# Kernel tuning notes

Measured on AMD Instinct MI355X. Metric: run time of the kernel, lower is better.

Reference implementation:

```python
"""Hybrid decoder block: adaLN-conditioned macaron SwiGLU FFNs around a parallel, gate-merged pair of token mixers (chunkwise multi-scale retention and differential attention with ALiBi), followed by a final RMSNorm.

Inputs:  x (BATCH, SEQ, D_MODEL) float32, c (BATCH, D_MODEL) float32 conditioning vector, plus per-layer parameters stacked on a leading DEPTH axis.
Output:  (BATCH, SEQ, D_MODEL).
"""
import math
import jax, jax.numpy as jnp
from jax import lax

D_MODEL = 1024
BATCH = 8
SEQ = 2048
DEPTH = 1

RET_HEADS = 4
RET_QK_DIM = D_MODEL // RET_HEADS
RET_V_DIM = 2 * RET_QK_DIM
RET_CHUNK = 128
DIFF_HEAD_DIM = 64
DIFF_HEADS = D_MODEL // (2 * DIFF_HEAD_DIM)
DIFF_V_DIM = 2 * DIFF_HEAD_DIM
Q_BLOCK = 128
D_FF = 2816
N_BRANCH = 2
N_SUB = 3
N_MOD = 3
EPS = 1e-6

RET_QK_W = RET_HEADS * RET_QK_DIM
RET_V_W = RET_HEADS * RET_V_DIM
DIFF_QK_W = DIFF_HEADS * 2 * DIFF_HEAD_DIM
DIFF_V_W = DIFF_HEADS * DIFF_V_DIM
GATE_W = N_BRANCH * D_MODEL
IN_W = 2 * RET_QK_W + 2 * RET_V_W + 2 * DIFF_QK_W + DIFF_V_W + GATE_W
SPLIT_POINTS = (
    RET_QK_W,
    2 * RET_QK_W,
    2 * RET_QK_W + RET_V_W,
    2 * RET_QK_W + 2 * RET_V_W,
    2 * RET_QK_W + 2 * RET_V_W + DIFF_QK_W,
    2 * RET_QK_W + 2 * RET_V_W + 2 * DIFF_QK_W,
    2 * RET_QK_W + 2 * RET_V_W + 2 * DIFF_QK_W + DIFF_V_W,
)


def lambda_init(layer_idx):
    return 0.8 - 0.6 * math.exp(-0.3 * layer_idx)


def rmsnorm(x, g):
    xf = x.astype(jnp.float32)
    y = xf * lax.rsqrt(jnp.mean(xf * xf, axis=-1, keepdims=True) + EPS)
    return (y * g.astype(jnp.float32)).astype(x.dtype)


def modulate(x, g, shift, scale):
    return rmsnorm(x, g) * (1 + scale[:, None, :]) + shift[:, None, :]


def swiglu(h, w_in, w_out):
    a, b = jnp.split(h @ w_in, 2, axis=-1)
    return (jax.nn.silu(a) * b) @ w_out


def retention_chunkwise(q, k, v):
    """Causal multi-scale retention, chunkwise-recurrent form.
    q, k: (B, S, H, dk); v: (B, S, H, dv), float32. Returns (B, S, H, dv)."""
    B, S, H, dk = q.shape
    dv = v.shape[-1]
    C = RET_CHUNK
    N = S // C
    log_g = jnp.log1p(-jnp.exp2(-5.0 - jnp.arange(H, dtype=jnp.float32)))
    pos = jnp.arange(C, dtype=jnp.float32)
    rel = pos[:, None] - pos[None, :]
    decay_intra = jnp.where(rel[None] >= 0,
                            jnp.exp(jnp.maximum(rel, 0.0)[None] * log_g[:, None, None]),
                            0.0)
    xi = jnp.exp((pos + 1.0)[None, :] * log_g[:, None])[..., None]
    zeta = jnp.exp((C - 1.0 - pos)[None, :] * log_g[:, None])[..., None]
    g_chunk = jnp.exp(C * log_g)[:, None, None]

    def to_chunks(t):
        return t.reshape(B, N, C, H, t.shape[-1]).transpose(1, 0, 3, 2, 4)

    def step(R, inp):
        qc, kc, vc = inp
        intra = jnp.einsum('bhcd,bhsd->bhcs', qc, kc) * decay_intra
        o = (jnp.einsum('bhcs,bhse->bhce', intra, vc)
             + jnp.einsum('bhcd,bhde->bhce', qc, R) * xi)
        R = R * g_chunk + jnp.einsum('bhsd,bhse->bhde', kc * zeta, vc)
        return R, o

    R0 = jnp.zeros((B, H, dk, dv), jnp.float32)
    _, o = lax.scan(step, R0, (to_chunks(q), to_chunks(k), to_chunks(v)))
    return o.transpose(1, 0, 3, 2, 4).reshape(B, S, H, dv)


def diff_attention(q, k, v, lam):
    """Causal differential attention with ALiBi, swept over 128-query blocks.
    q, k: (B, H, 2, S, dh) float32; v: (B, H, S, dv) float32. Returns (B, S, H, dv)."""
    B, H, _, S, dh = q.shape
    dv = v.shape[-1]
    nb = S // Q_BLOCK
    scale = dh ** -0.5
    slopes = jnp.exp2(-8.0 * (jnp.arange(H, dtype=jnp.float32) + 1.0) / H)
    kpos = jnp.arange(S)

    def block(i):
        start = i * Q_BLOCK
        qb = lax.dynamic_slice_in_dim(q, start, Q_BLOCK, axis=3)
        qpos = start + jnp.arange(Q_BLOCK)
        dist = (qpos[:, None] - kpos[None, :]).astype(jnp.float32)
        bias = -slopes[:, None, None] * dist
        s = jnp.einsum('bhmqd,bhmkd->bhmqk', qb, k) * scale + bias[None, :, None]
        s = jnp.where(dist >= 0, s, -jnp.inf)
        p = jax.nn.softmax(s, axis=-1)
        a = p[:, :, 0] - lam * p[:, :, 1]
        return jnp.einsum('bhqk,bhkd->bhqd', a, v)

    o = lax.map(block, jnp.arange(nb))
    return o.transpose(1, 0, 3, 2, 4).reshape(B, S, H, dv)


def setup_inputs(seed: int = 0) -> dict:
    key = jax.random.key(seed)
    ks = jax.random.split(key, 18)
    L, D, F = DEPTH, D_MODEL, D_FF
    nrm = lambda k, shape, fan_in: jax.random.normal(k, shape, jnp.float32) * fan_in ** -0.5
    return {
        "x": jax.random.normal(ks[0], (BATCH, SEQ, D), jnp.float32),
        "c": jax.random.normal(ks[1], (BATCH, D), jnp.float32),
        "w_cond": nrm(ks[2], (L, D, N_SUB * N_MOD * D), D),
        "b_cond": 0.01 * jax.random.normal(ks[3], (L, N_SUB * N_MOD * D), jnp.float32),
        "g_norm": 1.0 + 0.02 * jax.random.normal(ks[4], (L, N_SUB, D), jnp.float32),
        "w_ffn1_in": nrm(ks[5], (L, D, 2 * F), D),
        "w_ffn1_out": nrm(ks[6], (L, F, D), F),
        "w_in": nrm(ks[7], (L, D, IN_W), D),
        "w_ret_out": nrm(ks[8], (L, RET_V_W, D), RET_V_W),
        "diff_lambda": 0.1 * jax.random.normal(ks[9], (L, 4, DIFF_HEAD_DIM), jnp.float32),
        "diff_subln": 1.0 + 0.02 * jax.random.normal(ks[10], (L, DIFF_V_DIM), jnp.float32),
        "w_diff_out": nrm(ks[11], (L, DIFF_V_W, D), DIFF_V_W),
        "w_out": nrm(ks[12], (L, D, D), D),
        "w_ffn2_in": nrm(ks[13], (L, D, 2 * F), D),
        "w_ffn2_out": nrm(ks[14], (L, F, D), F),
        "g_final": 1.0 + 0.02 * jax.random.normal(ks[15], (D,), jnp.float32),
    }


def reference(x, c, w_cond, b_cond, g_norm, w_ffn1_in, w_ffn1_out, w_in, w_ret_out,
              diff_lambda, diff_subln, w_diff_out, w_out, w_ffn2_in, w_ffn2_out, g_final):
    B, S, D = x.shape
    c_act = jax.nn.silu(c)
    for l in range(DEPTH):
        mod = (c_act @ w_cond[l] + b_cond[l]).reshape(B, N_SUB, N_MOD, D)

        h = modulate(x, g_norm[l, 0], mod[:, 0, 0], mod[:, 0, 1])
        x = x + 0.5 * mod[:, 0, 2][:, None, :] * swiglu(h, w_ffn1_in[l], w_ffn1_out[l])

        h = modulate(x, g_norm[l, 1], mod[:, 1, 0], mod[:, 1, 1])
        rq, rk, rv, rg, dq, dk_, dv_, gates = jnp.split(h @ w_in[l], SPLIT_POINTS, axis=-1)

        f32 = jnp.float32
        rq = rq.reshape(B, S, RET_HEADS, RET_QK_DIM).astype(f32)
        rk = rk.reshape(B, S, RET_HEADS, RET_QK_DIM).astype(f32) * RET_QK_DIM ** -0.5
        rv = rv.reshape(B, S, RET_HEADS, RET_V_DIM).astype(f32)
        ro = retention_chunkwise(rq, rk, rv)
        mu = jnp.mean(ro, axis=-1, keepdims=True)
        var = jnp.mean(jnp.square(ro - mu), axis=-1, keepdims=True)
        ro = ((ro - mu) * lax.rsqrt(var + EPS)).reshape(B, S, RET_V_W).astype(x.dtype)
        y_ret = (jax.nn.silu(rg) * ro) @ w_ret_out[l]

        lam_init = lambda_init(l)
        lp = diff_lambda[l].astype(f32)
        lam = jnp.exp(jnp.sum(lp[0] * lp[1])) - jnp.exp(jnp.sum(lp[2] * lp[3])) + lam_init
        dq = dq.reshape(B, S, DIFF_HEADS, 2, DIFF_HEAD_DIM).transpose(0, 2, 3, 1, 4).astype(f32)
        dk_ = dk_.reshape(B, S, DIFF_HEADS, 2, DIFF_HEAD_DIM).transpose(0, 2, 3, 1, 4).astype(f32)
        dv_ = dv_.reshape(B, S, DIFF_HEADS, DIFF_V_DIM).transpose(0, 2, 1, 3).astype(f32)
        do = diff_attention(dq, dk_, dv_, lam)
        do = rmsnorm(do, diff_subln[l]) * (1.0 - lam_init)
        y_diff = do.reshape(B, S, DIFF_V_W).astype(x.dtype) @ w_diff_out[l]

        gates = jax.nn.sigmoid(gates.reshape(B, S, N_BRANCH, D))
        y = gates[:, :, 0] * y_ret + gates[:, :, 1] * y_diff
        x = x + mod[:, 1, 2][:, None, :] * (y @ w_out[l])

        h = modulate(x, g_norm[l, 2], mod[:, 2, 0], mod[:, 2, 1])
        x = x + 0.5 * mod[:, 2, 2][:, None, :] * swiglu(h, w_ffn2_in[l], w_ffn2_out[l])

    return rmsnorm(x, g_final)
```

## Files before the change

kernel.hip:

```cpp
#include <hip/hip_runtime.h>
#include <hip/hip_cooperative_groups.h>
#include <cstdio>
#include <cstdint>
namespace cg = cooperative_groups;

#define LAS __attribute__((address_space(3)))
#define DI __device__ __forceinline__
typedef unsigned short bf16_t;
typedef short bf16x8 __attribute__((ext_vector_type(8)));
typedef float f32x4 __attribute__((ext_vector_type(4)));
typedef float f32x16 __attribute__((ext_vector_type(16)));
typedef unsigned u32x4 __attribute__((ext_vector_type(4)));
typedef unsigned u32x2 __attribute__((ext_vector_type(2)));
typedef short s16x4 __attribute__((ext_vector_type(4)));

constexpr int D = 1024, SEQ = 2048, NB = 8, M = NB * SEQ, FF = 2816, INW = 11264, NMOD = 9216;
constexpr int GB = 4, MG = GB * SEQ;
constexpr int C_RQ = 0, C_RK = 1024, C_RV = 2048, C_RG = 4096, C_DQ = 6144, C_DK = 7168, C_DV = 8192, C_GT = 9216;
constexpr float EPS = 1e-6f;
constexpr size_t MiB = 1u << 20;
constexpr size_t WS_CTL = 0, WS_MOD = 4096, WS_W1I = 1 * MiB, WS_W1O = 12 * MiB, WS_WIN = 18 * MiB, WS_WRO = 40 * MiB, WS_WDO = 44 * MiB, WS_WO = 46 * MiB,
                 WS_H = 48 * MiB, WS_BIG = 80 * MiB, WS_END = 256 * MiB;
constexpr int LDS_BYTES = 131072 + 256;

DI unsigned cvt_pk_bf16(float lo, float hi) { unsigned r; asm volatile("v_cvt_pk_bf16_f32 %0, %1, %2" : "=v"(r) : "v"(lo), "v"(hi)); return r; }
DI float bf_lo(unsigned w) { return __uint_as_float(w << 16); }
DI float bf_hi(unsigned w) { return __uint_as_float(w & 0xffff0000u); }
DI float sigmoidf_(float x) { return __builtin_amdgcn_rcpf(1.f + __expf(-x)); }
DI float siluf_(float x) { return x * sigmoidf_(x); }
DI int olane() { int l = __builtin_amdgcn_mbcnt_hi(~0u, __builtin_amdgcn_mbcnt_lo(~0u, 0u)); asm volatile("" : "+v"(l)); return l; }
DI float wave_sum(float v) {
    int l = __builtin_amdgcn_mbcnt_hi(~0u, __builtin_amdgcn_mbcnt_lo(~0u, 0u)); asm volatile("" : "+v"(l));
#pragma unroll
    for (int o = 1; o < 64; o <<= 1) v += __uint_as_float(__builtin_amdgcn_ds_bpermute((l ^ o) << 2, __float_as_uint(v)));
    return v;
}
DI float xhalf_sum(float v) { auto rr = __builtin_amdgcn_permlane32_swap(__float_as_uint(v), __float_as_uint(v), false, false); return __uint_as_float(rr[0]) + __uint_as_float(rr[1]); }
DI float xhalf_max(float v) { auto rr = __builtin_amdgcn_permlane32_swap(__float_as_uint(v), __float_as_uint(v), false, false); return fmaxf(__uint_as_float(rr[0]), __uint_as_float(rr[1])); }

namespace pg8 {
constexpr int BM = 256, BK = 64, HALF = 128, HTB = HALF * BK * 2, STAGE_BYTES = 8 * HTB, NXCD = 8, WGM = 8;
__host__ __device__ __forceinline__ int lds_byte(int r, int c) { const int st = (r >> 4) * 2 + (c >> 5), rr = r & 15, cc = c & 31, ob = rr * 64 + cc * 2; return st * 1024 + (ob ^ (((ob >> 9) & 1) << 5)); }
__host__ __device__ __forceinline__ void stage_rc(int b, int& R, int& C) { const int st = b / 1024, sb = b % 1024, swz = sb ^ (((sb >> 9) & 1) << 5); R = (st >> 1) * 16 + swz / 64; C = (st & 1) * 32 + (swz % 64) / 2; }
__host__ __device__ __forceinline__ int perm32(int rho) { const int n = rho >> 4, i = rho & 15; return 8 * (i >> 2) + 4 * n + (i & 3); }

struct Unit { int pm, pn; };
struct Gemm { const bf16_t* A; const bf16_t* Bt; int M, N, K, lda, ldb; };

struct StaticOrder {
    int nM, nN, nwg, G, c;
    __host__ __device__ void init(int M_, int N_, int G_, int c_) { nM = M_ / BM; nN = N_ / BM; nwg = nM * nN; G = G_; c = c_; }
    __host__ __device__ bool next(int i, Unit& u) const {
        const long L = (long)i * G + c; if (L >= nwg) return false;
        int wgid = (int)L; { const int q = nwg / NXCD, r = nwg % NXCD, xcd = wgid % NXCD, off = wgid / NXCD; wgid = (xcd < r ? xcd * (q + 1) : r * (q + 1) + (xcd - r) * q) + off; }
        const int nig = WGM * nN, gid = wgid / nig, fm = gid * WGM, gsz = (nM - fm) < WGM ? (nM - fm) : WGM;
        u.pm = fm + ((wgid % nig) % gsz); u.pn = (wgid % nig) / gsz; return true;
    }
};


struct EpiSwiglu {
    static constexpr bool PERM = true;
    bf16_t* U; int ldc;
    DI void operator()(const f32x4 (&acc)[2][2][4][2], const Unit& u, int wr, int wc, int fr, int fq) const {
        const int row0 = u.pm * BM + wr * 64 + fr, col0 = u.pn * 128 + wc * 32 + 8 * fq;
#pragma unroll
        for (int ai = 0; ai < 2; ++ai)
#pragma unroll
            for (int m = 0; m < 4; ++m) {
                bf16_t* rowp = U + (size_t)(row0 + ai * HALF + m * 16) * ldc + col0;
                const f32x4 a0 = acc[ai][0][m][0], a1 = acc[ai][0][m][1], b0 = acc[ai][1][m][0], b1 = acc[ai][1][m][1];
                float v[8];
#pragma unroll
                for (int i = 0; i < 4; ++i) { v[i] = siluf_(a0[i]) * b0[i]; v[4 + i] = siluf_(a1[i]) * b1[i]; }
                u32x4 w; w.x = cvt_pk_bf16(v[0], v[1]); w.y = cvt_pk_bf16(v[2], v[3]); w.z = cvt_pk_bf16(v[4], v[5]); w.w = cvt_pk_bf16(v[6], v[7]);
                *(u32x4*)rowp = w;
            }
    }
};
struct EpiResid {
    static constexpr bool PERM = false;
    const float* base; float* out; const float* gate; float coef; int b0;
    DI void operator()(const f32x4 (&acc)[2][2][4][2], const Unit& u, int wr, int wc, int fr, int fq) const {
        const int row0 = u.pm * BM + wr * 64 + fr, col0 = u.pn * BM + wc * 32 + 4 * fq;
        const float* gp = gate + (size_t)(b0 + (u.pm >> 3)) * NMOD + col0;
        f32x4 gv[2][2];
#pragma unroll
        for (int bj = 0; bj < 2; ++bj)
#pragma unroll
            for (int n = 0; n < 2; ++n) gv[bj][n] = *(const f32x4*)(gp + bj * HALF + n * 16) * coef;
#pragma unroll
        for (int ai = 0; ai < 2; ++ai)
#pragma unroll
            for (int m = 0; m < 4; ++m) {
                const size_t off = (size_t)(row0 + ai * HALF + m * 16) * D + col0;
#pragma unroll
                for (int bj = 0; bj < 2; ++bj)
#pragma unroll
                    for (int n = 0; n < 2; ++n) { const f32x4 x = *(const f32x4*)(base + off + bj * HALF + n * 16); *(f32x4*)(out + off + bj * HALF + n * 16) = x + gv[bj][n] * acc[ai][bj][m][n]; }
            }
    }
};
struct EpiProj {
    static constexpr bool PERM = true;
    bf16_t* P;
    DI void operator()(const f32x4 (&acc)[2][2][4][2], const Unit& u, int wr, int wc, int fr, int fq) const {
        const int row0 = u.pm * BM + wr * 64 + fr, col0 = u.pn * BM + wc * 32 + 8 * fq;
        const int t = u.pn >> 2; const int act = (t == 1) ? 1 : ((t == 4 || t == 5) ? 2 : ((t >= 9) ? 3 : 0));
#pragma unroll
        for (int ai = 0; ai < 2; ++ai)
#pragma unroll
            for (int m = 0; m < 4; ++m) {
                bf16_t* rowp = P + (size_t)(row0 + ai * HALF + m * 16) * INW + col0;
#pragma unroll
                for (int bj = 0; bj < 2; ++bj) {
                    f32x4 v0 = acc[ai][bj][m][0], v1 = acc[ai][bj][m][1];
                    if (act == 1) { v0 = v0 * 0.0625f; v1 = v1 * 0.0625f; }
                    else if (act == 2) {
#pragma unroll
                        for (int i = 0; i < 4; ++i) { v0[i] = siluf_(v0[i]); v1[i] = siluf_(v1[i]); } }
                    else if (act == 3) {
#pragma unroll
                        for (int i = 0; i < 4; ++i) { v0[i] = sigmoidf_(v0[i]); v1[i] = sigmoidf_(v1[i]); } }
                    u32x4 w; w.x = cvt_pk_bf16(v0[0], v0[1]); w.y = cvt_pk_bf16(v0[2], v0[3]); w.z = cvt_pk_bf16(v1[0], v1[1]); w.w = cvt_pk_bf16(v1[2], v1[3]);
                    *(u32x4*)(rowp + bj * HALF) = w;
                }
            }
    }
};
struct EpiY {
    static constexpr bool PERM = true;
    bf16_t* P; int gcol; int add;
    DI void operator()(const f32x4 (&acc)[2][2][4][2], const Unit& u, int wr, int wc, int fr, int fq) const {
        const int row0 = u.pm * BM + wr * 64 + fr, col0 = u.pn * BM + wc * 32 + 8 * fq;
#pragma unroll
        for (int ai = 0; ai < 2; ++ai)
#pragma unroll
            for (int m = 0; m < 4; ++m) {
                bf16_t* rowp = P + (size_t)(row0 + ai * HALF + m * 16) * INW + col0;
#pragma unroll
                for (int bj = 0; bj < 2; ++bj) {
                    const f32x4 v0 = acc[ai][bj][m][0], v1 = acc[ai][bj][m][1];
                    const u32x4 g = *(const u32x4*)(rowp + gcol + bj * HALF);
                    float o[8];
                    o[0] = bf_lo(g.x) * v0[0]; o[1] = bf_hi(g.x) * v0[1]; o[2] = bf_lo(g.y) * v0[2]; o[3] = bf_hi(g.y) * v0[3];
                    o[4] = bf_lo(g.z) * v1[0]; o[5] = bf_hi(g.z) * v1[1]; o[6] = bf_lo(g.w) * v1[2]; o[7] = bf_hi(g.w) * v1[3];
                    if (add) { const u32x4 y = *(const u32x4*)(rowp + bj * HALF);
                        o[0] += bf_lo(y.x); o[1] += bf_hi(y.x); o[2] += bf_lo(y.y); o[3] += bf_hi(y.y); o[4] += bf_lo(y.z); o[5] += bf_hi(y.z); o[6] += bf_lo(y.w); o[7] += bf_hi(y.w); }
                    u32x4 w; w.x = cvt_pk_bf16(o[0], o[1]); w.y = cvt_pk_bf16(o[2], o[3]); w.z = cvt_pk_bf16(o[4], o[5]); w.w = cvt_pk_bf16(o[6], o[7]);
                    *(u32x4*)(rowp + bj * HALF) = w;
                }
            }
    }
};

template <class Epi, class Sched>
DI void gemm_phase(LAS unsigned char* lds, const Gemm g, const Sched& S, const Epi& E, const int wid) {
    const int lane = olane(), tid = wid * 64 + lane, wr = wid >> 2, wc = wid & 3, fr = lane & 15, fq = lane >> 4;
    const int K = g.K, nt = K / BK;
    unsigned voffA[2], voffB[2];
#pragma unroll
    for (int i = 0; i < 2; ++i) { int R, C; stage_rc(tid * 16 + i * 8192, R, C); const int Rb = Epi::PERM ? ((R & ~31) + perm32(R & 31)) : R;
        voffA[i] = (unsigned)(R * g.lda + C) * 2u; voffB[i] = (unsigned)(Rb * g.ldb + C) * 2u; }
    const size_t kstep = (size_t)(BK * 2);
    const size_t hsA = (size_t)HALF * g.lda * 2, hsB = (size_t)HALF * g.ldb * 2;
    const size_t tsA = 2 * hsA, tsB = 2 * hsB;
    const unsigned ldsw = (unsigned)wid * 1024u;
    const int aoff = lds_byte(wr * 64 + fr, fq * 8), boff = lds_byte(wc * 32 + fr, fq * 8);
#define PG8_SA(b, h) (((b) * 2 + (h)) * HTB)
#define PG8_SB(b, h) ((4 + (b) * 2 + (h)) * HTB)
#define PG8_STAGE(bufoff, gbase, voff) do { _Pragma("unroll") for (int _i = 0; _i < 2; ++_i) \
        __builtin_amdgcn_global_load_lds((const unsigned*)((const char*)(gbase) + (voff)[_i]), (LAS unsigned*)(lds + (bufoff) + ldsw + _i * 8192), 16, 0, 0); } while (0)
#define PG8_LDA(dst, b, h) do { _Pragma("unroll") for (int m = 0; m < 4; ++m) _Pragma("unroll") for (int k = 0; k < 2; ++k) dst[m][k] = *(const LAS bf16x8*)(lds + PG8_SA(b, h) + aoff + m * 2048 + k * 1024); } while (0)
#define PG8_LDB(dst, b, h) do { _Pragma("unroll") for (int n = 0; n < 2; ++n) _Pragma("unroll") for (int k = 0; k < 2; ++k) dst[n][k] = *(const LAS bf16x8*)(lds + PG8_SB(b, h) + boff + n * 2048 + k * 1024); } while (0)
#define PG8_MMA(ai, bj, At, Bt) do { __builtin_amdgcn_s_setprio(1); _Pragma("unroll") for (int m = 0; m < 4; ++m) _Pragma("unroll") for (int n = 0; n < 2; ++n) _Pragma("unroll") for (int k = 0; k < 2; ++k) \
        acc[ai][bj][m][n] = __builtin_amdgcn_mfma_f32_16x16x32_bf16(Bt[n][k], At[m][k], acc[ai][bj][m][n], 0, 0, 0); __builtin_amdgcn_s_setprio(0); } while (0)
#define PG8_WAIT_V(n) asm volatile("s_waitcnt vmcnt(" #n ")" ::: "memory")
#define PG8_WAIT_L(n) asm volatile("s_waitcnt lgkmcnt(" #n ")" ::: "memory")
#define PG8_BAR __builtin_amdgcn_s_barrier()
#define PG8_SCHED __builtin_amdgcn_sched_barrier(0)
    Unit cur, nxt; int ui = 0;
    if (!S.next(0, cur)) return;
    f32x4 acc[2][2][4][2];
#pragma unroll
    for (int a = 0; a < 2; ++a)
#pragma unroll
        for (int b = 0; b < 2; ++b)
#pragma unroll
            for (int m = 0; m < 4; ++m)
#pragma unroll
                for (int n = 0; n < 2; ++n) acc[a][b][m][n] = (f32x4){0.f, 0.f, 0.f, 0.f};
    bf16x8 At[4][2], B0[2][2], B1[2][2];
    const char* cA = (const char*)g.A + (size_t)cur.pm * tsA; const char* cB = (const char*)g.Bt + (size_t)cur.pn * tsB;
    PG8_STAGE(PG8_SB(0, 0), cB, voffB); PG8_STAGE(PG8_SB(0, 1), cB + hsB, voffB); PG8_STAGE(PG8_SA(0, 0), cA, voffA); PG8_STAGE(PG8_SA(0, 1), cA + hsA, voffA);
    if (wr == 1) PG8_BAR;
    PG8_WAIT_V(2); PG8_BAR;
    PG8_STAGE(PG8_SB(1, 0), cB + kstep, voffB); PG8_STAGE(PG8_SA(1, 0), cA + kstep, voffA); PG8_STAGE(PG8_SB(1, 1), cB + hsB + kstep, voffB);
    PG8_WAIT_V(6); PG8_BAR;
    for (;;) {
        const bool has_next = S.next(ui + 1, nxt);
        const char* nA = has_next ? (const char*)g.A + (size_t)nxt.pm * tsA : cA; const char* nB = has_next ? (const char*)g.Bt + (size_t)nxt.pn * tsB : cB;
        for (int t = 0; t < nt; t += 2) {
            const bool last = (t == nt - 2);
            const char* a1 = cA + (size_t)(t + 1) * kstep;
            const char* a2 = last ? nA : cA + (size_t)(t + 2) * kstep; const char* b2 = last ? nB : cB + (size_t)(t + 2) * kstep;
            const char* a3 = a2 + kstep; const char* b3 = b2 + kstep;
            PG8_LDB(B0, 0, 0); PG8_LDB(B1, 0, 1); PG8_SCHED; PG8_LDA(At, 0, 0); PG8_STAGE(PG8_SA(1, 1), a1 + hsA, voffA);
            PG8_WAIT_V(8); PG8_WAIT_L(0); PG8_BAR; PG8_MMA(0, 0, At, B0); PG8_MMA(0, 1, At, B1); PG8_BAR; PG8_SCHED;
            PG8_LDA(At, 0, 1); PG8_STAGE(PG8_SB(0, 0), b2, voffB); PG8_STAGE(PG8_SB(0, 1), b2 + hsB, voffB); PG8_STAGE(PG8_SA(0, 0), a2, voffA);
            PG8_WAIT_V(8); PG8_WAIT_L(0); PG8_BAR; PG8_MMA(1, 0, At, B0); PG8_MMA(1, 1, At, B1); PG8_BAR; PG8_SCHED;
            PG8_LDB(B0, 1, 0); PG8_LDB(B1, 1, 1); PG8_SCHED; PG8_LDA(At, 1, 0); PG8_STAGE(PG8_SA(0, 1), a2 + hsA, voffA);
            PG8_WAIT_V(8); PG8_WAIT_L(0); PG8_BAR; PG8_MMA(0, 0, At, B0); PG8_MMA(0, 1, At, B1); PG8_BAR; PG8_SCHED;
            PG8_LDA(At, 1, 1); PG8_STAGE(PG8_SB(1, 0), b3, voffB); PG8_STAGE(PG8_SB(1, 1), b3 + hsB, voffB); PG8_STAGE(PG8_SA(1, 0), a3, voffA);
            PG8_WAIT_V(8); PG8_WAIT_L(0); PG8_BAR; PG8_MMA(1, 0, At, B0); PG8_MMA(1, 1, At, B1); PG8_BAR; PG8_SCHED;
        }
        if (wr == 0) PG8_BAR;
        E(acc, cur, wr, wc, fr, fq);
        if (!has_next) break;
#pragma unroll
        for (int a = 0; a < 2; ++a)
#pragma unroll
            for (int b = 0; b < 2; ++b)
#pragma unroll
                for (int m = 0; m < 4; ++m)
#pragma unroll
                    for (int n = 0; n < 2; ++n) acc[a][b][m][n] = (f32x4){0.f, 0.f, 0.f, 0.f};
        cur = nxt; cA = nA; cB = nB; ++ui;
        if (wr == 1) PG8_BAR;
    }
    PG8_WAIT_V(0);
    PG8_BAR;
#undef PG8_SA
#undef PG8_SB
#undef PG8_STAGE
#undef PG8_LDA
#undef PG8_LDB
#undef PG8_MMA
#undef PG8_WAIT_V
#undef PG8_WAIT_L
#undef PG8_BAR
#undef PG8_SCHED
}
}

namespace att {
typedef short v4i16_t __attribute__((ext_vector_type(4)));
DI int fsw(int row) { return ((row & 3) << 2) | ((row >> 2) & 3); }
DI s16x4 vtr(LAS const unsigned char* p) { return __builtin_bit_cast(s16x4, __builtin_amdgcn_ds_read_tr16_b64_v4i16((LAS v4i16_t*)p)); }
DI void dma16(const void* g, LAS unsigned char* l) { __builtin_amdgcn_global_load_lds((const unsigned*)g, (LAS unsigned*)l, 16, 0, 0); }
#define MFMA32(a, b, c) __builtin_amdgcn_mfma_f32_32x32x16_bf16((a), (b), (c), 0, 0, 0)
DI bf16x8 pack8(const f32x16& x, int s8) {
    u32x4 p; p.x = cvt_pk_bf16(x[s8 + 0], x[s8 + 1]); p.y = cvt_pk_bf16(x[s8 + 2], x[s8 + 3]); p.z = cvt_pk_bf16(x[s8 + 4], x[s8 + 5]); p.w = cvt_pk_bf16(x[s8 + 6], x[s8 + 7]);
    return __builtin_bit_cast(bf16x8, p);
}
#define WAITV0() asm volatile("s_waitcnt vmcnt(0)" ::: "memory")

DI void diff_unit(LAS unsigned char* lds, bf16_t* P, int b, int head, int qb, float lam, const float* subln, const int wid) {
    const int lane = olane(), r = lane & 31, h = lane >> 5;
    const int mp = wid >> 2, qg = wid & 3, q0 = 128 * qb + 32 * qg, iq = q0 + r;
    bf16_t* rowb = P + (size_t)b * SEQ * INW;
    bf16x8 qf[4];
    { const bf16_t* qp = rowb + (size_t)iq * INW + C_DQ + head * 128 + mp * 64 + 8 * h;
#pragma unroll
      for (int ks = 0; ks < 4; ++ks) qf[ks] = *(const bf16x8*)(qp + 16 * ks); }
    const int NT = 2 * (qb + 1);
    unsigned koff[2], voff[2];
#pragma unroll
    for (int i = 0; i < 2; ++i) { const int L = wid * 2 + i, row = 4 * L + (lane >> 4), p = lane & 15, ch = p ^ fsw(row);
        koff[i] = (unsigned)(row * INW + C_DK + head * 128 + ch * 8) * 2u; voff[i] = (unsigned)(row * INW + C_DV + head * 128 + ch * 8) * 2u; }
    const char* gb = (const char*)rowb;
    const float slope = __builtin_amdgcn_exp2f(-(float)(head + 1));
    const float c1 = 0.125f * 1.4426950408889634f, c2 = slope * 1.4426950408889634f;
    const int fr_ = fsw(r);
    int kadr[4];
#pragma unroll
    for (int ks = 0; ks < 4; ++ks) kadr[ks] = 256 * r + 16 * ((8 * mp + 2 * ks + h) ^ fr_);
    const int i16 = lane & 15, q4 = i16 >> 2, p4 = i16 & 3, gg = (lane >> 4) & 1;
    int vlow[2], ebx[4];
#pragma unroll
    for (int jh = 0; jh < 2; ++jh) vlow[jh] = 256 * (8 * jh + 4 * h + q4) + 16 * ((2 * gg + (p4 >> 1)) ^ (2 * jh + h)) + 8 * (p4 & 1);
#pragma unroll
    for (int eb = 0; eb < 4; ++eb) ebx[eb] = 64 * (eb ^ q4);
    f32x16 o[4];
#pragma unroll
    for (int eb = 0; eb < 4; ++eb) o[eb] = (f32x16){};
    float mrun = -1e30f, lrun = 0.f;
#define DIFF_DMA(t, bi) do { const char* src_ = gb + (size_t)(t) * 64 * INW * 2; _Pragma("unroll") for (int i_ = 0; i_ < 2; ++i_) { \
        dma16(src_ + koff[i_], lds + (bi) * 32768 + (wid * 2 + i_) * 1024); dma16(src_ + voff[i_], lds + (bi) * 32768 + 16384 + (wid * 2 + i_) * 1024); } } while (0)
    DIFF_DMA(0, 0);
    for (int t = 0; t < NT; ++t) {
        WAITV0(); __syncthreads();
        if (t + 1 < NT) DIFF_DMA(t + 1, (t + 1) & 1);
        if (64 * t <= q0 + 31) {
            LAS const unsigned char* Kb = lds + (t & 1) * 32768; LAS const unsigned char* Vb = Kb + 16384;
            f32x16 st[2];
#pragma unroll
            for (int kb = 0; kb < 2; ++kb) { st[kb] = (f32x16){};
#pragma unroll
                for (int ks = 0; ks < 4; ++ks) { const bf16x8 kf = *(const LAS bf16x8*)(Kb + kb * 8192 + kadr[ks]); st[kb] = MFMA32(kf, qf[ks], st[kb]); } }
            const float base = (float)(64 * t + 4 * h - iq) * c2;
            const int lim = iq - 64 * t - 4 * h;
            const bool msk = (64 * t + 63 > q0);
            float mx = -1e30f;
#pragma unroll
            for (int kb = 0; kb < 2; ++kb)
#pragma unroll
                for (int i = 0; i < 16; ++i) { const int jrel = 32 * kb + (i & 3) + 8 * (i >> 2);
                    float s = st[kb][i] * c1 + (base + c2 * (float)jrel);
                    if (msk && jrel > lim) s = -INFINITY;
                    st[kb][i] = s; mx = fmaxf(mx, s); }
            mx = xhalf_max(mx);
            const float mnew = fmaxf(mrun, mx), alpha = __builtin_amdgcn_exp2f(mrun - mnew);
            mrun = mnew;
            float ls = 0.f;
#pragma unroll
            for (int kb = 0; kb < 2; ++kb)
#pragma unroll
                for (int i = 0; i < 16; ++i) { const float p = __builtin_amdgcn_exp2f(st[kb][i] - mnew); st[kb][i] = p; ls += p; }
            lrun = lrun * alpha + ls;
#pragma unroll
            for (int eb = 0; eb < 4; ++eb) o[eb] = o[eb] * alpha;
            bf16x8 pf[4];
#pragma unroll
            for (int s = 0; s < 4; ++s) pf[s] = pack8(st[s >> 1], 8 * (s & 1));
#pragma unroll
            for (int s = 0; s < 4; ++s)
#pragma unroll
                for (int eb = 0; eb < 4; ++eb) {
                    const s16x4 lo = vtr(Vb + vlow[0] + ebx[eb] + 4096 * s), hi = vtr(Vb + vlow[1] + ebx[eb] + 4096 * s);
                    const bf16x8 vf = __builtin_shufflevector(lo, hi, 0, 1, 2, 3, 4, 5, 6, 7);
                    o[eb] = MFMA32(vf, pf[s], o[eb]);
                }
        }
    }
#undef DIFF_DMA
    { const float lt = xhalf_sum(lrun), inv = 1.f / lt;
#pragma unroll
      for (int eb = 0; eb < 4; ++eb) o[eb] = o[eb] * inv; }
    __syncthreads();
    LAS float* X = (LAS float*)(lds + qg * 16384);
    if (mp == 1) {
#pragma unroll
        for (int eb = 0; eb < 4; ++eb)
#pragma unroll
            for (int i = 0; i < 16; ++i) X[(eb * 16 + i) * 64 + lane] = o[eb][i];
    }
    __syncthreads();
    if (mp == 0) {
        float ss = 0.f;
#pragma unroll
        for (int eb = 0; eb < 4; ++eb)
#pragma unroll
            for (int i = 0; i < 16; ++i) { const float d = o[eb][i] - lam * X[(eb * 16 + i) * 64 + lane]; o[eb][i] = d; ss += d * d; }
        ss = xhalf_sum(ss);
        const float rs = __builtin_amdgcn_rsqf(ss * (1.f / 128.f) + EPS) * 0.8f;
        bf16_t* op = rowb + (size_t)iq * INW + C_DQ + head * 128 + 4 * h;
#pragma unroll
        for (int eb = 0; eb < 4; ++eb)
#pragma unroll
            for (int g4 = 0; g4 < 4; ++g4) { const int e = 32 * eb + 8 * g4; const f32x4 w = *(const f32x4*)(subln + e + 4 * h);
                u32x2 v; v.x = cvt_pk_bf16(o[eb][4 * g4 + 0] * rs * w[0], o[eb][4 * g4 + 1] * rs * w[1]); v.y = cvt_pk_bf16(o[eb][4 * g4 + 2] * rs * w[2], o[eb][4 * g4 + 3] * rs * w[3]);
                *(u32x2*)(op + e) = v; }
    }
    __syncthreads();
}

DI void ret_unit(LAS unsigned char* lds, bf16_t* P, int b, int head, int qb, const int wid) {
    const int lane = olane(), r = lane & 31, h = lane >> 5;
    const int hh = wid >> 2, qg = wid & 3, q0 = 128 * qb + 32 * qg, iq = q0 + r;
    bf16_t* rowb = P + (size_t)b * SEQ * INW;
    bf16x8 qf[8];
    { const bf16_t* qp = rowb + (size_t)iq * INW + C_RQ + head * 256 + 128 * hh + 8 * h;
#pragma unroll
      for (int ks = 0; ks < 8; ++ks) qf[ks] = *(const bf16x8*)(qp + 16 * ks); }
    const int NT = 4 * (qb + 1);
    unsigned goff[6];
#pragma unroll
    for (int i = 0; i < 6; ++i) { const int L = wid * 6 + i;
        if (L < 16) { const int row = 2 * L + (lane >> 5), pos = lane & 31, ch = (pos & 16) + ((pos & 15) ^ fsw(row)); goff[i] = (unsigned)(row * INW + C_RK + head * 256 + ch * 8) * 2u; }
        else { const int row = L - 16, ch = (lane & 48) + ((lane & 15) ^ fsw(row)); goff[i] = (unsigned)(row * INW + C_RV + head * 512 + ch * 8) * 2u; } }
    const char* gb = (const char*)rowb;
    const float lg = __builtin_amdgcn_logf(1.f - __builtin_amdgcn_exp2f(-5.f - (float)head));
    const int fr_ = fsw(r);
    const int i16 = lane & 15, q4 = i16 >> 2, p4 = i16 & 3, gg = (lane >> 4) & 1;
    int vlow[2], ebx[4];
#pragma unroll
    for (int jh = 0; jh < 2; ++jh) vlow[jh] = 1024 * (8 * jh + 4 * h + q4) + 16 * ((2 * gg + (p4 >> 1)) ^ (2 * jh + h)) + 8 * (p4 & 1) + 512 * hh;
#pragma unroll
    for (int e3 = 0; e3 < 4; ++e3) ebx[e3] = 64 * (e3 ^ q4);
    LAS float* XS = (LAS float*)(lds + 98304 + wid * 4096) + lane;
    LAS const float* XP = (LAS const float*)(lds + 98304 + (wid ^ 4) * 4096) + lane;
    f32x16 o[8];
#pragma unroll
    for (int eb = 0; eb < 8; ++eb) o[eb] = (f32x16){};
#define RET_DMA(t, bi) do { const char* src_ = gb + (size_t)(t) * 32 * INW * 2; _Pragma("unroll") for (int i_ = 0; i_ < 6; ++i_) dma16(src_ + goff[i_], lds + (bi) * 49152 + (wid * 6 + i_) * 1024); } while (0)
    RET_DMA(0, 0);
    for (int t = 0; t < NT; ++t) {
        WAITV0(); __syncthreads();
        if (t + 1 < NT) RET_DMA(t + 1, (t + 1) & 1);
        const bool live = (32 * t <= q0 + 31);
        LAS const unsigned char* Kb = lds + (t & 1) * 49152; LAS const unsigned char* Vb = Kb + 16384;
        f32x16 st = (f32x16){};
        if (live) {
#pragma unroll
            for (int ks = 0; ks < 8; ++ks) { const bf16x8 kf = *(const LAS bf16x8*)(Kb + 512 * r + 256 * hh + 16 * ((2 * ks + h) ^ fr_)); st = MFMA32(kf, qf[ks], st); }
#pragma unroll
            for (int i = 0; i < 16; ++i) XS[i * 64] = st[i];
        }
        __syncthreads();
        if (live) {
#pragma unroll
            for (int i = 0; i < 16; ++i) st[i] += XP[i * 64];
            const float dist0 = (float)(iq - 32 * t - 4 * h);
            const bool msk = (32 * t + 31 > q0);
#pragma unroll
            for (int i = 0; i < 16; ++i) { const float d = dist0 - (float)((i & 3) + 8 * (i >> 2));
                float p = st[i] * __builtin_amdgcn_exp2f(lg * d);
                if (msk && d < 0.f) p = 0.f;
                st[i] = p; }
            bf16x8 pf[2];
            pf[0] = pack8(st, 0); pf[1] = pack8(st, 8);
#pragma unroll
            for (int s = 0; s < 2; ++s)
#pragma unroll
                for (int eb = 0; eb < 8; ++eb) {
                    const int co = 256 * (eb >> 2) + 16384 * s;
                    const s16x4 lo = vtr(Vb + vlow[0] + ebx[eb & 3] + co), hi = vtr(Vb + vlow[1] + ebx[eb & 3] + co);
                    const bf16x8 vf = __builtin_shufflevector(lo, hi, 0, 1, 2, 3, 4, 5, 6, 7);
                    o[eb] = MFMA32(vf, pf[s], o[eb]);
                }
        }
    }
#undef RET_DMA
    float s1 = 0.f, s2 = 0.f;
#pragma unroll
    for (int eb = 0; eb < 8; ++eb)
#pragma unroll
        for (int i = 0; i < 16; ++i) { const float v = o[eb][i]; s1 += v; s2 += v * v; }
    s1 = xhalf_sum(s1); s2 = xhalf_sum(s2);
    __syncthreads();
    LAS float* ST = (LAS float*)lds;
    if (h == 0) { ST[(wid * 32 + r) * 2] = s1; ST[(wid * 32 + r) * 2 + 1] = s2; }
    __syncthreads();
    { const float t1 = s1 + ST[((wid ^ 4) * 32 + r) * 2], t2 = s2 + ST[((wid ^ 4) * 32 + r) * 2 + 1];
      const float mean = t1 * (1.f / 512.f); const float var = fmaxf(t2 * (1.f / 512.f) - mean * mean, 0.f);
      const float rstd = __builtin_amdgcn_rsqf(var + EPS);
      bf16_t* op = rowb + (size_t)iq * INW + C_RG + head * 512 + 256 * hh + 4 * h;
#pragma unroll
      for (int eb = 0; eb < 8; ++eb)
#pragma unroll
          for (int g4 = 0; g4 < 4; ++g4) { bf16_t* pp = op + 32 * eb + 8 * g4; const u32x2 gq = *(const u32x2*)pp;
              u32x2 v; v.x = cvt_pk_bf16((o[eb][4 * g4 + 0] - mean) * rstd * bf_lo(gq.x), (o[eb][4 * g4 + 1] - mean) * rstd * bf_hi(gq.x));
              v.y = cvt_pk_bf16((o[eb][4 * g4 + 2] - mean) * rstd * bf_lo(gq.y), (o[eb][4 * g4 + 3] - mean) * rstd * bf_hi(gq.y));
              *(u32x2*)pp = v; } }
    __syncthreads();
}
}

DI void tr_item(const float* W, int K, int N, bf16_t* WT, int mode, LAS float* scr, int item, int lane) {
    const int nblk = N / 32, kb = item / nblk, nb = item % nblk, k0 = 64 * kb, n0 = 32 * nb;
    int rowbase = n0;
    if (mode) { const int which = n0 / FF, j = n0 - which * FF; rowbase = 256 * (j / 128) + 128 * which + (j % 128); }
#pragma unroll 8
    for (int i = 0; i < 32; ++i) { const int kk = 2 * i + (lane >> 5); scr[kk * 33 + (lane & 31)] = W[(size_t)(k0 + kk) * N + n0 + (lane & 31)]; }
    asm volatile("s_waitcnt lgkmcnt(0)" ::: "memory");
    const int c = lane & 7;
#pragma unroll
    for (int j = 0; j < 4; ++j) { const int n = (lane >> 3) + 8 * j; const LAS float* s = scr + (8 * c) * 33 + n;
        u32x4 o; o.x = cvt_pk_bf16(s[0 * 33], s[1 * 33]); o.y = cvt_pk_bf16(s[2 * 33], s[3 * 33]); o.z = cvt_pk_bf16(s[4 * 33], s[5 * 33]); o.w = cvt_pk_bf16(s[6 * 33], s[7 * 33]);
        *(u32x4*)(WT + (size_t)(rowbase + n) * K + k0 + 8 * c) = o; }
    asm volatile("s_waitcnt lgkmcnt(0)" ::: "memory");
}
DI void modulate_rows(const float* X, const float* g, const float* modsub, bf16_t* H, int ngw, const int wid) {
    const int lane = olane(), gw = blockIdx.x * 8 + wid;
    for (int m = gw; m < M; m += ngw) {
        const float* shift = modsub + (size_t)(m >> 11) * NMOD; const float* scale = shift + D;
        const f32x4* xr = (const f32x4*)(X + (size_t)m * D) + lane;
        f32x4 v[4]; float ss = 0.f;
#pragma unroll
        for (int j = 0; j < 4; ++j) { v[j] = xr[64 * j]; ss += (v[j].x * v[j].x + v[j].y * v[j].y) + (v[j].z * v[j].z + v[j].w * v[j].w); }
        const float rstd = __builtin_amdgcn_rsqf(wave_sum(ss) * (1.f / D) + EPS);
#pragma unroll
        for (int j = 0; j < 4; ++j) { const int k = 4 * (lane + 64 * j);
            const f32x4 gv = *(const f32x4*)(g + k), sc = *(const f32x4*)(scale + k), sh = *(const f32x4*)(shift + k);
            const f32x4 y = (v[j] * rstd * gv) * (sc + 1.f) + sh;
            u32x2 w; w.x = cvt_pk_bf16(y.x, y.y); w.y = cvt_pk_bf16(y.z, y.w);
            *(u32x2*)(H + (size_t)m * D + k) = w; }
    }
}

struct Args { const float* in[16]; float* out; unsigned char* ws; };

__global__ void __launch_bounds__(512, 2) mega(Args a) {
    extern __shared__ __attribute__((aligned(16))) unsigned char lds_raw[];
    LAS unsigned char* lds = (LAS unsigned char*)lds_raw;
    cg::grid_group grid = cg::this_grid();
    const int wid = __builtin_amdgcn_readfirstlane((int)threadIdx.x >> 6);
    const int G = gridDim.x, ngw = G * 8;
    unsigned char* ws = a.ws;
    const float* x_in = a.in[0];
    float* out = a.out;
    float* mod = (float*)(ws + WS_MOD);
    unsigned* ctl = (unsigned*)(ws + WS_CTL);
    bf16_t* W1I = (bf16_t*)(ws + WS_W1I); bf16_t* W1O = (bf16_t*)(ws + WS_W1O); bf16_t* WIN = (bf16_t*)(ws + WS_WIN);
    bf16_t* WRO = (bf16_t*)(ws + WS_WRO); bf16_t* WDO = (bf16_t*)(ws + WS_WDO); bf16_t* WO = (bf16_t*)(ws + WS_WO);
    bf16_t* H = (bf16_t*)(ws + WS_H); bf16_t* BIG = (bf16_t*)(ws + WS_BIG);
    LAS unsigned* sflag = (LAS unsigned*)(lds + 131072);

    for (int item = blockIdx.x; item < NMOD / 64; item += G) {
        const int lane = olane(), tid = wid * 64 + lane;
        LAS float* cs = (LAS float*)lds; LAS float* red = (LAS float*)(lds + 32768);
        for (int i = tid; i < NB * D; i += 512) cs[i] = siluf_(a.in[1][i]);
        __syncthreads();
        const int col = item * 64 + lane, k0 = wid * 128;
        float acc[8];
#pragma unroll
        for (int b = 0; b < 8; ++b) acc[b] = 0.f;
        const float* wp = a.in[2] + (size_t)k0 * NMOD + col;
#pragma unroll 8
        for (int k = 0; k < 128; ++k) { const float w = wp[(size_t)k * NMOD];
#pragma unroll
            for (int b = 0; b < 8; ++b) acc[b] += cs[b * D + k0 + k] * w; }
#pragma unroll
        for (int b = 0; b < 8; ++b) red[(wid * 8 + b) * 64 + lane] = acc[b];
        __syncthreads();
        { float s = 0.f;
#pragma unroll
          for (int w = 0; w < 8; ++w) s += red[(w * 8 + wid) * 64 + lane];
          mod[(size_t)wid * NMOD + col] = s + a.in[3][col]; }
        __syncthreads();
    }
    {
        const int lane = olane(), gw = blockIdx.x * 8 + wid;
        LAS float* scr = (LAS float*)(lds + wid * 16384);
        constexpr int I_FI = (D / 64) * (2 * FF / 32), I_FO = (FF / 64) * (D / 32), I_IN = (D / 64) * (INW / 32), I_RO = (2048 / 64) * (D / 32), I_DO = (D / 64) * (D / 32);
        constexpr int NIT = I_FI + I_FO + I_IN + I_RO + 2 * I_DO;
        for (int it = gw; it < NIT; it += ngw) {
            int r = it;
            if (r < I_FI) { tr_item(a.in[5], D, 2 * FF, W1I, 1, scr, r, lane); continue; } r -= I_FI;
            if (r < I_FO) { tr_item(a.in[6], FF, D, W1O, 0, scr, r, lane); continue; } r -= I_FO;
            if (r < I_IN) { tr_item(a.in[7], D, INW, WIN, 0, scr, r, lane); continue; } r -= I_IN;
            if (r < I_RO) { tr_item(a.in[8], 2048, D, WRO, 0, scr, r, lane); continue; } r -= I_RO;
            if (r < I_DO) { tr_item(a.in[11], D, D, WDO, 0, scr, r, lane); continue; } r -= I_DO;
            tr_item(a.in[12], D, D, WO, 0, scr, r, lane);
        }
    }
    grid.sync();

#pragma unroll 1
    for (int stage = 0; stage < 2; ++stage) {
        modulate_rows(stage == 0 ? x_in : out, a.in[4] + (stage == 0 ? 0 : 2 * D), mod + (stage == 0 ? 0 : 2 * 3 * D), H, ngw, wid);
        grid.sync();
        { pg8::Gemm g{H, W1I, M, 2 * FF, D, D, D}; pg8::StaticOrder S; S.init(M, 2 * FF, G, (int)blockIdx.x);
          pg8::EpiSwiglu E{BIG, FF};
          pg8::gemm_phase<pg8::EpiSwiglu, pg8::StaticOrder>(lds, g, S, E, wid); }
        grid.sync();
        { pg8::Gemm g{BIG, W1O, M, D, FF, FF, FF}; pg8::StaticOrder S; S.init(M, D, G, (int)blockIdx.x);
          pg8::EpiResid E{stage == 0 ? x_in : out, out, mod + (stage == 0 ? 0 : 2 * 3 * D) + 2 * D, 0.5f, 0};
          pg8::gemm_phase<pg8::EpiResid, pg8::StaticOrder>(lds, g, S, E, wid); }
        grid.sync();
        if (stage == 1) break;

        modulate_rows(out, a.in[4] + D, mod + 3 * D, H, ngw, wid);
        {
            const int lane = olane(), gw = blockIdx.x * 8 + wid;
            LAS float* scr = (LAS float*)(lds + wid * 16384);
            constexpr int I_FI = (D / 64) * (2 * FF / 32), I_FO = (FF / 64) * (D / 32);
            for (int it = gw; it < I_FI + I_FO; it += ngw) {
                if (it < I_FI) tr_item(a.in[13], D, 2 * FF, W1I, 1, scr, it, lane);
                else tr_item(a.in[14], FF, D, W1O, 0, scr, it - I_FI, lane);
            }
        }
        grid.sync();
        { const int lane = olane(); const float* lp = a.in[9]; const float s01 = wave_sum(lp[lane] * lp[64 + lane]), s23 = wave_sum(lp[128 + lane] * lp[192 + lane]);
          if (wid == 0 && lane == 0) ((LAS float*)sflag)[1] = __expf(s01) - __expf(s23) + 0.2f; }
#pragma unroll 1
        for (int grp = 0; grp < NB / GB; ++grp) {
            { pg8::Gemm g{H + (size_t)grp * MG * D, WIN, MG, INW, D, D, D}; pg8::StaticOrder S; S.init(MG, INW, G, (int)blockIdx.x);
              pg8::EpiProj E{BIG};
              pg8::gemm_phase<pg8::EpiProj, pg8::StaticOrder>(lds, g, S, E, wid); }
            grid.sync();
            for (;;) {
                if (wid == 0 && olane() == 0) sflag[0] = atomicAdd(ctl + 64 * grp, 1u);
                __syncthreads();
                const int u = (int)sflag[0];
                __syncthreads();
                if (u >= 256 + 512) break;
                if (u < 256) { const int qb = 15 - (u >> 4), bh = u & 15; att::ret_unit(lds, BIG, bh >> 2, bh & 3, qb, wid); }
                else { const int j = u - 256, qb = 15 - (j >> 5), bh = j & 31; att::diff_unit(lds, BIG, bh >> 3, bh & 7, qb, ((LAS float*)sflag)[1], a.in[10], wid); }
            }
            grid.sync();
            { pg8::StaticOrder S; S.init(MG, D, G, (int)blockIdx.x);
              { pg8::Gemm g{BIG + C_RG, WRO, MG, D, 2048, INW, 2048}; pg8::EpiY E{BIG, C_GT, 0}; pg8::gemm_phase<pg8::EpiY, pg8::StaticOrder>(lds, g, S, E, wid); }
              { pg8::Gemm g{BIG + C_DQ, WDO, MG, D, D, INW, D}; pg8::EpiY E{BIG, C_GT + D, 1}; pg8::gemm_phase<pg8::EpiY, pg8::StaticOrder>(lds, g, S, E, wid); } }
            grid.sync();
            { pg8::Gemm g{BIG, WO, MG, D, D, INW, D}; pg8::StaticOrder S; S.init(MG, D, G, (int)blockIdx.x);
              float* o2 = out + (size_t)grp * MG * D;
              pg8::EpiResid E{o2, o2, mod + 3 * D + 2 * D, 1.0f, grp * GB};
              pg8::gemm_phase<pg8::EpiResid, pg8::StaticOrder>(lds, g, S, E, wid); }
            grid.sync();
        }
    }
    const int lane = olane(), gw = blockIdx.x * 8 + wid;
    for (int m = gw; m < M; m += ngw) {
        f32x4* xr = (f32x4*)(out + (size_t)m * D) + lane;
        f32x4 v[4]; float ss = 0.f;
#pragma unroll
        for (int j = 0; j < 4; ++j) { v[j] = xr[64 * j]; ss += (v[j].x * v[j].x + v[j].y * v[j].y) + (v[j].z * v[j].z + v[j].w * v[j].w); }
        const float rstd = __builtin_amdgcn_rsqf(wave_sum(ss) * (1.f / D) + EPS);
#pragma unroll
        for (int j = 0; j < 4; ++j) { const f32x4 gv = *(const f32x4*)(a.in[15] + 4 * (lane + 64 * j)); xr[64 * j] = v[j] * rstd * gv; }
    }
}

extern "C" void kernel_launch(void* const* d_in, const int* in_sizes, int n_in, void* d_out, int out_size, void* d_ws, size_t ws_size, hipStream_t stream) {
    static int grid = 0;
    if (grid == 0) {
        if (n_in != 16 || out_size != M * D || ws_size < WS_END) { fprintf(stderr, "kernel_launch: unexpected problem (n_in %d out %d ws %zu)\n", n_in, out_size, ws_size); grid = -1; return; }
        int dev = 0, cus = 0, per_cu = 0;
        hipGetDevice(&dev); hipDeviceGetAttribute(&cus, hipDeviceAttributeMultiprocessorCount, dev);
        hipFuncSetAttribute((const void*)mega, hipFuncAttributeMaxDynamicSharedMemorySize, LDS_BYTES);
        hipOccupancyMaxActiveBlocksPerMultiprocessor(&per_cu, (const void*)mega, 512, LDS_BYTES);
        if (per_cu < 1) { fprintf(stderr, "kernel_launch: occupancy query says %d blocks per CU\n", per_cu); per_cu = 1; }
        grid = cus * 1;
    }
    if (grid < 0) return;
    hipMemsetAsync((char*)d_ws + WS_CTL, 0, 4096, stream);
    Args a{};
    for (int i = 0; i < 16; ++i) a.in[i] = (const float*)d_in[i];
    a.out = (float*)d_out; a.ws = (unsigned char*)d_ws;
    void* args[] = {&a};
    hipError_t e = hipLaunchCooperativeKernel((const void*)mega, dim3(grid), dim3(512), args, LDS_BYTES, stream);
    if (e != hipSuccess) fprintf(stderr, "cooperative launch failed: %s (grid %d)\n", hipGetErrorString(e), grid);
}
```

Measured before the change: 2.123 ms.

## Replace cooperative grid.sync with hierarchical per-XCD atomic barrier

Replaces most cooperative-groups grid.sync calls with a custom two-level barrier. Blocks first arrive on a counter for their XCD, then one representative per XCD arrives on a top-level counter, and the release goes back through per-XCD generation words. The aim is to cut contention and latency at the roughly dozen grid-wide syncs per launch. In exchange it adds spin loops with timeouts and relies on explicit memory fences for correctness, and the zeroed control region grows to hold the barrier words.

```diff
diff --git a/kernel.hip b/kernel.hip
--- a/kernel.hip
+++ b/kernel.hip
@@ -19,7 +19,7 @@
 constexpr int C_RQ = 0, C_RK = 1024, C_RV = 2048, C_RG = 4096, C_DQ = 6144, C_DK = 7168, C_DV = 8192, C_GT = 9216;
 constexpr float EPS = 1e-6f;
 constexpr size_t MiB = 1u << 20;
-constexpr size_t WS_CTL = 0, WS_MOD = 4096, WS_W1I = 1 * MiB, WS_W1O = 12 * MiB, WS_WIN = 18 * MiB, WS_WRO = 40 * MiB, WS_WDO = 44 * MiB, WS_WO = 46 * MiB,
+constexpr size_t WS_CTL = 0, WS_BAR = 16384, CTL_ZERO = 65536, WS_MOD = 65536, WS_W1I = 1 * MiB, WS_W1O = 12 * MiB, WS_WIN = 18 * MiB, WS_WRO = 40 * MiB, WS_WDO = 44 * MiB, WS_WO = 46 * MiB,
                  WS_H = 48 * MiB, WS_BIG = 80 * MiB, WS_END = 256 * MiB;
 constexpr int LDS_BYTES = 131072 + 256;
 
@@ -489,6 +489,67 @@
     }
 }
 
+#define XB_TMO      128
+#define XB_XCNT(j)  (256  + 64 * (j))
+#define XB_XSUB(j)  (1280 + 64 * (j))
+#define XB_XGEN(j)  (2304 + 64 * (j))
+#define XB_TOP      3328
+#define XB_TOPGEN   3392
+#define XCD_BAR_WORDS 3456
+#define XB_SPIN_CAP (1u << 18)
+DI unsigned xb_ld(unsigned* p)              { return __hip_atomic_load(p, __ATOMIC_RELAXED, __HIP_MEMORY_SCOPE_AGENT); }
+DI unsigned xb_add(unsigned* p, unsigned v) { return __hip_atomic_fetch_add(p, v, __ATOMIC_RELAXED, __HIP_MEMORY_SCOPE_AGENT); }
+DI unsigned xb_xcc_id() { return (unsigned)__builtin_amdgcn_s_getreg((3 << 11) | 20) & 0xFu; }
+#define XB_SPIN(cond, bar) do { unsigned _sp = 0; while (cond) { __builtin_amdgcn_s_sleep(1); \
+    if ((++_sp & 255u) == 0u) { if (xb_ld(&(bar)[XB_TMO])) break; if (_sp > XB_SPIN_CAP) { atomicAdd(&(bar)[XB_TMO], 1u); break; } } } } while (0)
+struct XcdBarrier { unsigned* bar; unsigned x; volatile LAS unsigned* st; };
+DI XcdBarrier xcd_barrier_post(unsigned* bar, volatile LAS unsigned* st, bool lead) {
+    XcdBarrier b; b.bar = bar; b.x = xb_xcc_id(); b.st = st;
+    if (lead) (void)xb_add(&bar[XB_XCNT(b.x)], 1u);
+    return b;
+}
+DI void xcd_barrier_complete(unsigned* bar, unsigned x, unsigned& nloc, unsigned& nx) {
+    const unsigned G = gridDim.x * gridDim.y * gridDim.z;
+    unsigned sum, cnt, mine, sp = 0u;
+    for (;;) {
+        sum = 0u; cnt = 0u; mine = 0u;
+#pragma unroll
+        for (unsigned j = 0; j < 16; ++j) { const unsigned c = xb_ld(&bar[XB_XCNT(j)]); sum += c; cnt += (c > 0u) ? 1u : 0u; mine = (j == x) ? c : mine; }
+        if (sum == G) break;
+        __builtin_amdgcn_s_sleep(1);
+        if ((++sp & 255u) == 0u) { if (xb_ld(&bar[XB_TMO])) break; if (sp > XB_SPIN_CAP) { atomicAdd(&bar[XB_TMO], 1u); break; } }
+    }
+    nloc = mine > 0u ? mine : 1u; nx = cnt > 0u ? cnt : 1u;
+}
+DI void xcd_barrier(const XcdBarrier& b, bool lead) {
+    asm volatile("s_waitcnt vmcnt(0)" ::: "memory");
+    __syncthreads();
+    if (lead) {
+        unsigned* bar = b.bar;
+        __builtin_amdgcn_s_waitcnt(0);
+        unsigned nloc = b.st[0], nx = b.st[1];
+        if (nloc == 0u) { xcd_barrier_complete(bar, b.x, nloc, nx); b.st[0] = nloc; b.st[1] = nx; }
+        const unsigned old = xb_add(&bar[XB_XSUB(b.x)], 1u);
+        const unsigned gen = old / nloc;
+        if (old + 1u == (gen + 1u) * nloc) {
+            __builtin_amdgcn_fence(__ATOMIC_RELEASE, "agent");
+            asm volatile("s_waitcnt vmcnt(0)" ::: "memory");
+            const unsigned og = xb_add(&bar[XB_TOP], 1u);
+            const unsigned tg = og / nx;
+            if (og + 1u == (tg + 1u) * nx) xb_add(&bar[XB_TOPGEN], 1u);
+            else XB_SPIN(xb_ld(&bar[XB_TOPGEN]) == tg, bar);
+            __builtin_amdgcn_fence(__ATOMIC_ACQUIRE, "agent");
+            xb_add(&bar[XB_XGEN(b.x)], 1u);
+            asm volatile("s_waitcnt vmcnt(0)" ::: "memory");
+        } else {
+            XB_SPIN(xb_ld(&bar[XB_XGEN(b.x)]) == gen, bar);
+            __builtin_amdgcn_fence(__ATOMIC_ACQUIRE, "agent");
+            asm volatile("s_waitcnt vmcnt(0)" ::: "memory");
+        }
+    }
+    __syncthreads();
+}
+
 struct Args { const float* in[16]; float* out; unsigned char* ws; };
 
 __global__ void __launch_bounds__(512, 2) mega(Args a) {
@@ -506,6 +567,10 @@
     bf16_t* WRO = (bf16_t*)(ws + WS_WRO); bf16_t* WDO = (bf16_t*)(ws + WS_WDO); bf16_t* WO = (bf16_t*)(ws + WS_WO);
     bf16_t* H = (bf16_t*)(ws + WS_H); bf16_t* BIG = (bf16_t*)(ws + WS_BIG);
     LAS unsigned* sflag = (LAS unsigned*)(lds + 131072);
+    if (wid == 0) { const int l0 = olane(); if (l0 < 8) sflag[l0] = 0u; }
+    __syncthreads();
+    const XcdBarrier xbar = xcd_barrier_post((unsigned*)(ws + WS_BAR), (volatile LAS unsigned*)(sflag + 2), wid == 0 && olane() == 0);
+#define GSYNC() xcd_barrier(xbar, wid == 0 && olane() == 0)
 
     for (int item = blockIdx.x; item < NMOD / 64; item += G) {
         const int lane = olane(), tid = wid * 64 + lane;
@@ -550,15 +615,15 @@
 #pragma unroll 1
     for (int stage = 0; stage < 2; ++stage) {
         modulate_rows(stage == 0 ? x_in : out, a.in[4] + (stage == 0 ? 0 : 2 * D), mod + (stage == 0 ? 0 : 2 * 3 * D), H, ngw, wid);
-        grid.sync();
+        GSYNC();
         { pg8::Gemm g{H, W1I, M, 2 * FF, D, D, D}; pg8::StaticOrder S; S.init(M, 2 * FF, G, (int)blockIdx.x);
           pg8::EpiSwiglu E{BIG, FF};
           pg8::gemm_phase<pg8::EpiSwiglu, pg8::StaticOrder>(lds, g, S, E, wid); }
-        grid.sync();
+        GSYNC();
         { pg8::Gemm g{BIG, W1O, M, D, FF, FF, FF}; pg8::StaticOrder S; S.init(M, D, G, (int)blockIdx.x);
           pg8::EpiResid E{stage == 0 ? x_in : out, out, mod + (stage == 0 ? 0 : 2 * 3 * D) + 2 * D, 0.5f, 0};
           pg8::gemm_phase<pg8::EpiResid, pg8::StaticOrder>(lds, g, S, E, wid); }
-        grid.sync();
+        GSYNC();
         if (stage == 1) break;
 
         modulate_rows(out, a.in[4] + D, mod + 3 * D, H, ngw, wid);
@@ -571,7 +636,7 @@
                 else tr_item(a.in[14], FF, D, W1O, 0, scr, it - I_FI, lane);
             }
         }
-        grid.sync();
+        GSYNC();
         { const int lane = olane(); const float* lp = a.in[9]; const float s01 = wave_sum(lp[lane] * lp[64 + lane]), s23 = wave_sum(lp[128 + lane] * lp[192 + lane]);
           if (wid == 0 && lane == 0) ((LAS float*)sflag)[1] = __expf(s01) - __expf(s23) + 0.2f; }
 #pragma unroll 1
@@ -579,7 +644,7 @@
             { pg8::Gemm g{H + (size_t)grp * MG * D, WIN, MG, INW, D, D, D}; pg8::StaticOrder S; S.init(MG, INW, G, (int)blockIdx.x);
               pg8::EpiProj E{BIG};
               pg8::gemm_phase<pg8::EpiProj, pg8::StaticOrder>(lds, g, S, E, wid); }
-            grid.sync();
+            GSYNC();
             for (;;) {
                 if (wid == 0 && olane() == 0) sflag[0] = atomicAdd(ctl + 64 * grp, 1u);
                 __syncthreads();
@@ -589,16 +654,16 @@
                 if (u < 256) { const int qb = 15 - (u >> 4), bh = u & 15; att::ret_unit(lds, BIG, bh >> 2, bh & 3, qb, wid); }
                 else { const int j = u - 256, qb = 15 - (j >> 5), bh = j & 31; att::diff_unit(lds, BIG, bh >> 3, bh & 7, qb, ((LAS float*)sflag)[1], a.in[10], wid); }
             }
-            grid.sync();
+            GSYNC();
             { pg8::StaticOrder S; S.init(MG, D, G, (int)blockIdx.x);
               { pg8::Gemm g{BIG + C_RG, WRO, MG, D, 2048, INW, 2048}; pg8::EpiY E{BIG, C_GT, 0}; pg8::gemm_phase<pg8::EpiY, pg8::StaticOrder>(lds, g, S, E, wid); }
               { pg8::Gemm g{BIG + C_DQ, WDO, MG, D, D, INW, D}; pg8::EpiY E{BIG, C_GT + D, 1}; pg8::gemm_phase<pg8::EpiY, pg8::StaticOrder>(lds, g, S, E, wid); } }
-            grid.sync();
+            GSYNC();
             { pg8::Gemm g{BIG, WO, MG, D, D, INW, D}; pg8::StaticOrder S; S.init(MG, D, G, (int)blockIdx.x);
               float* o2 = out + (size_t)grp * MG * D;
               pg8::EpiResid E{o2, o2, mod + 3 * D + 2 * D, 1.0f, grp * GB};
               pg8::gemm_phase<pg8::EpiResid, pg8::StaticOrder>(lds, g, S, E, wid); }
-            grid.sync();
+            GSYNC();
         }
     }
     const int lane = olane(), gw = blockIdx.x * 8 + wid;
@@ -625,7 +690,7 @@
         grid = cus * 1;
     }
     if (grid < 0) return;
-    hipMemsetAsync((char*)d_ws + WS_CTL, 0, 4096, stream);
+    hipMemsetAsync((char*)d_ws + WS_CTL, 0, CTL_ZERO, stream);
     Args a{};
     for (int i = 0; i < 16; ++i) a.in[i] = (const float*)d_in[i];
     a.out = (float*)d_out; a.ws = (unsigned char*)d_ws;
```

Result: faster. 1.778 ms (-16.3%).
